# Performance work log

Measured on AMD Instinct MI355X. Metric: run time of the kernel, lower is better.

Reference implementation:

```python
"""Hybrid bidirectional encoder trunk: DEPTH interleaved post-norm (DeepNorm) layers.

Layer i uses token mixer (i mod 2) alone, and every layer is wrapped in a
macaron pair of half-step SwiGLU FFNs:
    x <- LN(alpha*x + 0.5*FFN_a(x))
    x <- LN(alpha*x + Mixer_{i mod 2}(x))
    x <- LN(alpha*x + 0.5*FFN_b(x))
Mixer 0: bidirectional S5-style grouped complex-diagonal SSM (ZOH, associative scan
         in each direction, directions summed) + D*x, GELU, full GLU.
Mixer 1: 2-D neighbourhood attention over a (ROWS x GRID_W) token grid with a
         clamped min(8,ROWS) x 16 window and learned per-head 2-D relative bias.
Input  x: (BATCH, SEQ, D_MODEL) float32.  Output: (BATCH, SEQ, D_MODEL).
"""
import math
import jax
import jax.numpy as jnp
from jax import lax
import numpy as np

D_MODEL = 2048
BATCH = 4
SEQ = 4096
DEPTH = 2

GRID_W = 64
N_HEADS = 16
HEAD_DIM = D_MODEL // N_HEADS
WIN_H = 8
WIN_W = 16
S5_GROUP = 16
S5_GROUPS = D_MODEL // S5_GROUP
S5_STATE = 64
D_FF = ((8 * D_MODEL // 3 + 127) // 128) * 128
N_MIXERS = 2
N_A = (DEPTH + 1) // 2
N_B = DEPTH // 2
ALPHA = (2 * DEPTH) ** 0.25
BETA = (8 * DEPTH) ** -0.25
LN_EPS = 1e-5
MIN_NEG_RE = -1e-4


def layer_norm(x, g, b):
    xf = x.astype(jnp.float32)
    mu = jnp.mean(xf, axis=-1, keepdims=True)
    xc = xf - mu
    var = jnp.mean(xc * xc, axis=-1, keepdims=True)
    y = xc * lax.rsqrt(var + LN_EPS) * g.astype(jnp.float32) + b.astype(jnp.float32)
    return y.astype(x.dtype)


def swiglu(x, w_gate, w_up, w_down):
    return (jax.nn.silu(x @ w_gate) * (x @ w_up)) @ w_down


def _complex_combine(left, right):
    a1r, a1i, b1r, b1i = left
    a2r, a2i, b2r, b2i = right
    ar = a2r * a1r - a2i * a1i
    ai = a2r * a1i + a2i * a1r
    br = a2r * b1r - a2i * b1i + b2r
    bi = a2r * b1i + a2i * b1r + b2i
    return (ar, ai, br, bi)


def s5_direction(u, lam_re, lam_im, log_dt, b_re, b_im, c_re, c_im, reverse):
    """u: (B, L, G, GC) f32. lam_*: (G, P). log_dt: (G,). b_*: (G, P, GC). c_*: (G, GC, P).
    Returns Re(C s_t): (B, L, G, GC)."""
    L = u.shape[1]
    lr = jnp.minimum(lam_re.astype(jnp.float32), MIN_NEG_RE)
    li = lam_im.astype(jnp.float32)
    dt = jnp.exp(log_dt.astype(jnp.float32))[:, None]
    mag = jnp.exp(lr * dt)
    lb_re = mag * jnp.cos(li * dt)
    lb_im = mag * jnp.sin(li * dt)
    den = lr * lr + li * li
    nr = lb_re - 1.0
    ni = lb_im
    f_re = (nr * lr + ni * li) / den
    f_im = (ni * lr - nr * li) / den
    br = b_re.astype(jnp.float32)
    bi = b_im.astype(jnp.float32)
    bb_re = f_re[:, :, None] * br - f_im[:, :, None] * bi
    bb_im = f_re[:, :, None] * bi + f_im[:, :, None] * br
    bu_re = jnp.einsum('blgc,gpc->blgp', u, bb_re)
    bu_im = jnp.einsum('blgc,gpc->blgp', u, bb_im)
    a_re = jnp.broadcast_to(lb_re[None, None], (1, L) + lb_re.shape)
    a_im = jnp.broadcast_to(lb_im[None, None], (1, L) + lb_im.shape)
    _, _, s_re, s_im = lax.associative_scan(
        _complex_combine, (a_re, a_im, bu_re, bu_im), reverse=reverse, axis=1)
    return (jnp.einsum('blgp,gcp->blgc', s_re, c_re.astype(jnp.float32))
            - jnp.einsum('blgp,gcp->blgc', s_im, c_im.astype(jnp.float32)))


def s5_mixer(x, lam_re, lam_im, log_dt, b_re, b_im, c_re, c_im, d_skip, w_val, w_gate):
    """x: (B, L, D). Direction-stacked params have leading axis 2 (forward, backward)."""
    Bsz, L, D = x.shape
    u = x.astype(jnp.float32).reshape(Bsz, L, S5_GROUPS, S5_GROUP)
    y_f = s5_direction(u, lam_re[0], lam_im[0], log_dt[0], b_re[0], b_im[0],
                       c_re[0], c_im[0], reverse=False)
    y_b = s5_direction(u, lam_re[1], lam_im[1], log_dt[1], b_re[1], b_im[1],
                       c_re[1], c_im[1], reverse=True)
    y = (y_f + y_b).reshape(Bsz, L, D) + d_skip.astype(jnp.float32) * x.astype(jnp.float32)
    g = jax.nn.gelu(y).astype(x.dtype)
    return (g @ w_val) * jax.nn.sigmoid(g @ w_gate)


def natten_mixer(x, w_qkv, rpb, w_out):
    """x: (B, L, D); w_qkv: (D, 3D); rpb: (H, 2*WIN_H-1, 2*WIN_W-1); w_out: (D, D)."""
    Bsz, L, D = x.shape
    rows = L // GRID_W
    kh = min(WIN_H, rows)
    qkv = (x @ w_qkv).reshape(Bsz, rows, GRID_W, 3, N_HEADS, HEAD_DIM)
    q = qkv[:, :, :, 0] * (HEAD_DIM ** -0.5)
    k = qkv[:, :, :, 1]
    v = qkv[:, :, :, 2]
    cols = np.arange(GRID_W)
    col_start = np.clip(cols - WIN_W // 2, 0, GRID_W - WIN_W)
    col_idx = col_start[:, None] + np.arange(WIN_W)[None, :]
    col_off = col_idx - cols[:, None] + (WIN_W - 1)
    win_rows = jnp.arange(kh)

    def one_row(r):
        rs = jnp.clip(r - kh // 2, 0, rows - kh)
        k_rows = lax.dynamic_slice_in_dim(k, rs, kh, axis=1)
        v_rows = lax.dynamic_slice_in_dim(v, rs, kh, axis=1)
        k_win = k_rows[:, :, col_idx]
        v_win = v_rows[:, :, col_idx]
        q_r = lax.dynamic_index_in_dim(q, r, axis=1, keepdims=False)
        s = jnp.einsum('bchd,bicjhd->bhcij', q_r, k_win).astype(jnp.float32)
        row_off = rs + win_rows - r + (WIN_H - 1)
        bias = rpb[:, row_off][:, :, col_off]
        s = s + jnp.transpose(bias, (0, 2, 1, 3)).astype(jnp.float32)[None]
        p = jax.nn.softmax(s.reshape(Bsz, N_HEADS, GRID_W, kh * WIN_W), axis=-1)
        p = p.reshape(Bsz, N_HEADS, GRID_W, kh, WIN_W).astype(v.dtype)
        return jnp.einsum('bhcij,bicjhd->bchd', p, v_win)

    out = lax.map(one_row, jnp.arange(rows))
    out = jnp.moveaxis(out, 0, 1).reshape(Bsz, L, D)
    return out @ w_out


def setup_inputs(seed: int = 0) -> dict:
    key = jax.random.key(seed)
    ks = jax.random.split(key, 20)
    D, F, G, P, GC = D_MODEL, D_FF, S5_GROUPS, S5_STATE, S5_GROUP
    x = jax.random.normal(ks[0], (BATCH, SEQ, D), jnp.float32)
    ffn_w_gate = jax.random.normal(ks[1], (DEPTH, 2, D, F), jnp.float32) * D ** -0.5
    ffn_w_up = jax.random.normal(ks[2], (DEPTH, 2, D, F), jnp.float32) * D ** -0.5
    ffn_w_down = jax.random.normal(ks[3], (DEPTH, 2, F, D), jnp.float32) * (F ** -0.5 * BETA)
    ln_g = 1.0 + 0.02 * jax.random.normal(ks[4], (DEPTH, 3, D), jnp.float32)
    ln_b = 0.02 * jax.random.normal(ks[5], (DEPTH, 3, D), jnp.float32)
    s5_lam_re = -0.5 + 0.01 * jax.random.normal(ks[6], (N_A, 2, G, P), jnp.float32)
    n_idx = jnp.arange(P, dtype=jnp.float32)
    s5_lam_im = math.pi * n_idx + 0.01 * jax.random.normal(ks[7], (N_A, 2, G, P), jnp.float32)
    s5_log_dt = jax.random.uniform(ks[8], (N_A, 2, G), jnp.float32,
                                   minval=math.log(1e-3), maxval=math.log(1e-1))
    s5_b_re = jax.random.normal(ks[9], (N_A, 2, G, P, GC), jnp.float32) * (2 * GC) ** -0.5
    s5_b_im = jax.random.normal(ks[10], (N_A, 2, G, P, GC), jnp.float32) * (2 * GC) ** -0.5
    s5_c_re = jax.random.normal(ks[11], (N_A, 2, G, GC, P), jnp.float32) * (2 * P) ** -0.5
    s5_c_im = jax.random.normal(ks[12], (N_A, 2, G, GC, P), jnp.float32) * (2 * P) ** -0.5
    s5_d = jax.random.normal(ks[13], (N_A, D), jnp.float32)
    s5_w_glu_val = jax.random.normal(ks[14], (N_A, D, D), jnp.float32) * (D ** -0.5 * BETA)
    s5_w_glu_gate = jax.random.normal(ks[15], (N_A, D, D), jnp.float32) * D ** -0.5
    na_w_qkv = jax.random.normal(ks[16], (N_B, D, 3 * D), jnp.float32) * D ** -0.5
    na_rpb = 0.02 * jax.random.normal(ks[17], (N_B, N_HEADS, 2 * WIN_H - 1, 2 * WIN_W - 1), jnp.float32)
    na_w_out = jax.random.normal(ks[18], (N_B, D, D), jnp.float32) * (D ** -0.5 * BETA)
    return {"x": x, "ffn_w_gate": ffn_w_gate, "ffn_w_up": ffn_w_up, "ffn_w_down": ffn_w_down,
            "ln_g": ln_g, "ln_b": ln_b,
            "s5_lam_re": s5_lam_re, "s5_lam_im": s5_lam_im, "s5_log_dt": s5_log_dt,
            "s5_b_re": s5_b_re, "s5_b_im": s5_b_im, "s5_c_re": s5_c_re, "s5_c_im": s5_c_im,
            "s5_d": s5_d, "s5_w_glu_val": s5_w_glu_val, "s5_w_glu_gate": s5_w_glu_gate,
            "na_w_qkv": na_w_qkv, "na_rpb": na_rpb, "na_w_out": na_w_out}


def reference(x, ffn_w_gate, ffn_w_up, ffn_w_down, ln_g, ln_b,
              s5_lam_re, s5_lam_im, s5_log_dt, s5_b_re, s5_b_im, s5_c_re, s5_c_im,
              s5_d, s5_w_glu_val, s5_w_glu_gate, na_w_qkv, na_rpb, na_w_out):
    for i in range(DEPTH):
        f1 = swiglu(x, ffn_w_gate[i, 0], ffn_w_up[i, 0], ffn_w_down[i, 0])
        x = layer_norm(ALPHA * x + 0.5 * f1, ln_g[i, 0], ln_b[i, 0])
        j = i // N_MIXERS
        if i % N_MIXERS == 0:
            m = s5_mixer(x, s5_lam_re[j], s5_lam_im[j], s5_log_dt[j], s5_b_re[j], s5_b_im[j],
                         s5_c_re[j], s5_c_im[j], s5_d[j], s5_w_glu_val[j], s5_w_glu_gate[j])
        else:
            m = natten_mixer(x, na_w_qkv[j], na_rpb[j], na_w_out[j])
        x = layer_norm(ALPHA * x + m, ln_g[i, 1], ln_b[i, 1])
        f2 = swiglu(x, ffn_w_gate[i, 1], ffn_w_up[i, 1], ffn_w_down[i, 1])
        x = layer_norm(ALPHA * x + 0.5 * f2, ln_g[i, 2], ln_b[i, 2])
    return x
```

## Files before the change

kernel.hip:

```cpp
#include <hip/hip_runtime.h>
#include <hip/hip_cooperative_groups.h>
#include <cstdio>
#include <cstdint>
namespace cg = cooperative_groups;
namespace pg8 {
#define PG8_LAS __attribute__((address_space(3)))
typedef unsigned short bf16_t;
typedef short bf16x8 __attribute__((ext_vector_type(8)));
typedef float f32x4 __attribute__((ext_vector_type(4)));
typedef unsigned u32x4 __attribute__((ext_vector_type(4)));
constexpr int BM = 256, BK = 64, HALF = 128, HTB = HALF * BK * 2  , STAGE_BYTES = 8 * HTB, NXCD = 8, WGM = 8;

__host__ __device__ __forceinline__ int lds_byte(int r, int c) { const int st = (r >> 4) * 2 + (c >> 5), rr = r & 15, cc = c & 31, ob = rr * 64 + cc * 2; return st * 1024 + (ob ^ (((ob >> 9) & 1) << 5)); }
__host__ __device__ __forceinline__ void stage_rc(int b, int& R, int& C) { const int st = b / 1024, sb = b % 1024, swz = sb ^ (((sb >> 9) & 1) << 5); R = (st >> 1) * 16 + swz / 64; C = (st & 1) * 32 + (swz % 64) / 2; }
__host__ __device__ __forceinline__ int perm32(int rho) { const int n = rho >> 4, i = rho & 15; return 8 * (i >> 2) + 4 * n + (i & 3); }

struct Unit { int pm, pn; };
struct Gemm { const bf16_t* A; const bf16_t* Bt; int M, N, K; };

struct StaticOrder {
    int nM, nN, nwg, G, c;
    __host__ __device__ void init(int M, int N, int G_, int c_) { nM = M / BM; nN = N / BM; nwg = nM * nN; G = G_; c = c_; }
    __host__ __device__ bool next(int i, Unit& u) const {
        const long L = (long)i * G + c; if (L >= nwg) return false;
        int wgid = (int)L; { const int q = nwg / NXCD, r = nwg % NXCD, xcd = wgid % NXCD, off = wgid / NXCD; wgid = (xcd < r ? xcd * (q + 1) : r * (q + 1) + (xcd - r) * q) + off; }
        const int nig = WGM * nN, gid = wgid / nig, fm = gid * WGM, gsz = (nM - fm) < WGM ? (nM - fm) : WGM;
        u.pm = fm + ((wgid % nig) % gsz); u.pn = (wgid % nig) / gsz; return true;
    }
    __device__ __forceinline__ void a_ready(const Unit&) const {}
    __device__ __forceinline__ void done(const Unit&) const {}
};

__device__ __forceinline__ unsigned cvt_pk_bf16(float lo, float hi) { unsigned r; asm volatile("v_cvt_pk_bf16_f32 %0, %1, %2" : "=v"(r) : "v"(lo), "v"(hi)); return r; }
__device__ __forceinline__ float fast_sigmoid(float v) { return __builtin_amdgcn_rcpf(1.0f + __expf(-v)); }
constexpr float ALPHA_RES = 1.41421356237309515f;

struct EpiSwiGLU {
    static constexpr bool PERM = true, AFTER_DRAIN = false, SWAP = false;
    bf16_t* H; int ldh;
    __device__ __forceinline__ void operator()(const f32x4 (&acc)[2][2][4][2], const Unit& u, int wr, int wc, int fr, int fq) const {
        const int row0 = u.pm * BM + wr * 64 + fr, col0 = u.pn * HALF + wc * 32 + 8 * fq;
#pragma unroll
        for (int ai = 0; ai < 2; ++ai)
#pragma unroll
            for (int m = 0; m < 4; ++m) {
                bf16_t* rowp = H + (size_t)(row0 + ai * HALF + m * 16) * ldh + col0;
                float o[8];
#pragma unroll
                for (int n = 0; n < 2; ++n)
#pragma unroll
                    for (int e = 0; e < 4; ++e) { const float g = acc[ai][0][m][n][e], up = acc[ai][1][m][n][e]; o[4 * n + e] = g * fast_sigmoid(g) * up; }
                u32x4 w; w.x = cvt_pk_bf16(o[0], o[1]); w.y = cvt_pk_bf16(o[2], o[3]); w.z = cvt_pk_bf16(o[4], o[5]); w.w = cvt_pk_bf16(o[6], o[7]);
                *(u32x4*)rowp = w;
                asm volatile("" ::: "memory");
            }
    }
};
struct EpiResid {
    static constexpr bool PERM = true, AFTER_DRAIN = false, SWAP = false;
    const float* xin; float* Y; float scale;
    __device__ __forceinline__ void operator()(const f32x4 (&acc)[2][2][4][2], const Unit& u, int wr, int wc, int fr, int fq) const {
        const int row0 = u.pm * BM + wr * 64 + fr, col0 = u.pn * BM + wc * 32 + 8 * fq;
#pragma unroll
        for (int ai = 0; ai < 2; ++ai)
#pragma unroll
            for (int m = 0; m < 4; ++m) {
                const size_t off = (size_t)(row0 + ai * HALF + m * 16) * 2048 + col0;
#pragma unroll
                for (int bj = 0; bj < 2; ++bj)
#pragma unroll
                    for (int n = 0; n < 2; ++n) { const f32x4 xv = *(const f32x4*)(xin + off + bj * HALF + 4 * n);
                        *(f32x4*)(Y + off + bj * HALF + 4 * n) = xv * ALPHA_RES + acc[ai][bj][m][n] * scale; }
                asm volatile("" ::: "memory");
            }
    }
};
struct EpiGLU {
    static constexpr bool PERM = true, AFTER_DRAIN = false, SWAP = false;
    const float* xin; float* Y;
    __device__ __forceinline__ void operator()(const f32x4 (&acc)[2][2][4][2], const Unit& u, int wr, int wc, int fr, int fq) const {
        const int row0 = u.pm * BM + wr * 64 + fr, col0 = u.pn * HALF + wc * 32 + 8 * fq;
#pragma unroll
        for (int ai = 0; ai < 2; ++ai)
#pragma unroll
            for (int m = 0; m < 4; ++m) {
                const size_t off = (size_t)(row0 + ai * HALF + m * 16) * 2048 + col0;
#pragma unroll
                for (int n = 0; n < 2; ++n) { const f32x4 xv = *(const f32x4*)(xin + off + 4 * n); f32x4 o;
#pragma unroll
                    for (int e = 0; e < 4; ++e) o[e] = xv[e] * ALPHA_RES + acc[ai][0][m][n][e] * fast_sigmoid(acc[ai][1][m][n][e]);
                    *(f32x4*)(Y + off + 4 * n) = o; }
                asm volatile("" ::: "memory");
            }
    }
};
struct EpiQK {
    static constexpr bool PERM = true, AFTER_DRAIN = false, SWAP = false;
    bf16_t* Q; bf16_t* K; float qscale;
    __device__ __forceinline__ void operator()(const f32x4 (&acc)[2][2][4][2], const Unit& u, int wr, int wc, int fr, int fq) const {
        const int row0 = u.pm * BM + wr * 64 + fr; int colt = u.pn * BM; bf16_t* base = Q; float sc = qscale;
        if (colt >= 2048) { colt -= 2048; base = K; sc = 1.0f; }
        const int col0 = colt + wc * 32 + 8 * fq;
#pragma unroll
        for (int ai = 0; ai < 2; ++ai)
#pragma unroll
            for (int m = 0; m < 4; ++m) {
                bf16_t* rowp = base + (size_t)(row0 + ai * HALF + m * 16) * 2048 + col0;
#pragma unroll
                for (int bj = 0; bj < 2; ++bj) { const f32x4 v0 = acc[ai][bj][m][0] * sc, v1 = acc[ai][bj][m][1] * sc;
                    u32x4 w; w.x = cvt_pk_bf16(v0[0], v0[1]); w.y = cvt_pk_bf16(v0[2], v0[3]); w.z = cvt_pk_bf16(v1[0], v1[1]); w.w = cvt_pk_bf16(v1[2], v1[3]);
                    *(u32x4*)(rowp + bj * HALF) = w; }
            }
    }
};
struct EpiVT {
    static constexpr bool PERM = false, AFTER_DRAIN = false, SWAP = true;
    bf16_t* VT;
    __device__ __forceinline__ void operator()(const f32x4 (&acc)[2][2][4][2], const Unit& u, int wr, int wc, int fr, int fq) const {
        typedef unsigned u32x2 __attribute__((ext_vector_type(2)));
        const int tok0 = u.pm * BM + wr * 64 + 4 * fq, col0 = u.pn * BM + wc * 32 + fr;
#pragma unroll
        for (int bj = 0; bj < 2; ++bj)
#pragma unroll
            for (int n = 0; n < 2; ++n) {
                bf16_t* cp = VT + (size_t)(col0 + bj * HALF + n * 16) * 16384 + tok0;
#pragma unroll
                for (int ai = 0; ai < 2; ++ai)
#pragma unroll
                    for (int m = 0; m < 4; ++m) { const f32x4 v = acc[ai][bj][m][n]; u32x2 w; w.x = cvt_pk_bf16(v[0], v[1]); w.y = cvt_pk_bf16(v[2], v[3]);
                        *(u32x2*)(cp + ai * HALF + m * 16) = w; }
            }
    }
};


template <class Epi, class Sched, bool ALIGN_EPI = false, bool SP2 = false>
__device__ __forceinline__ void gemm_phase(PG8_LAS unsigned char* lds, const Gemm g, const Sched& S, const Epi& E) {
    int tid_opaque = threadIdx.x; asm volatile("" : "+v"(tid_opaque));
    const int tid = tid_opaque, wid = __builtin_amdgcn_readfirstlane(tid >> 6), lane = tid & 63, wr = wid >> 2, wc = wid & 3, fr = lane & 15, fq = lane >> 4;
    const int K = g.K, nt = K / BK;
    unsigned voffA[2], voffB[2];
#pragma unroll
    for (int i = 0; i < 2; ++i) { int R, C; stage_rc(tid * 16 + i * 8192, R, C); const int Rb = Epi::PERM ? ((R & ~31) + perm32(R & 31)) : R;
        voffA[i] = (unsigned)(R * K + C) * 2u; voffB[i] = (unsigned)(Rb * K + C) * 2u; }
    const size_t kstep = (size_t)(BK * 2);
    const size_t hstep = (size_t)HALF * K * 2;
// ... 89 lines not shown
                    for (int n = 0; n < 2; ++n) acc[a][b][m][n] = (f32x4){0.f, 0.f, 0.f, 0.f};
        cur = nxt; cA = nA; cB = nB; ++ui;
        if constexpr (ALIGN_EPI) { if (wr == 1) PG8_BAR; }
    }
    PG8_WAIT_V(0);
    if constexpr (!ALIGN_EPI) { if (wr == 0) PG8_BAR; }
    PG8_BAR;
    if constexpr (Epi::AFTER_DRAIN) { E.fused(acc, cur, wr, wc, fr, fq, lds, wid, lane); S.done(cur); }
#undef PG8_SA
#undef PG8_SB
#undef PG8_STAGE
#undef PG8_LDA
#undef PG8_LDB
#undef PG8_MMA
#undef PG8_WAIT_V
#undef PG8_WAIT_L
#undef PG8_BAR
#undef PG8_SCHED
}
}

#define LAS __attribute__((address_space(3)))
typedef unsigned short bf16;
typedef float f32x4 __attribute__((ext_vector_type(4)));
typedef float f32x2 __attribute__((ext_vector_type(2)));
typedef short bf16x8 __attribute__((ext_vector_type(8)));
typedef short bf16x4 __attribute__((ext_vector_type(4)));
typedef unsigned u32x4 __attribute__((ext_vector_type(4)));
typedef unsigned u32x2 __attribute__((ext_vector_type(2)));

constexpr int NWAVES = 8, NTHREADS = 512;
constexpr int M = 16384, DM = 2048, FF = 5504, SEQ = 4096, NBATCH = 4, NH = 16, HD = 128;
constexpr float LN_EPS = 1e-5f;
constexpr int LDS_BYTES = 147456;
constexpr size_t SZ_WGU = (size_t)2 * FF * DM * 2, SZ_WD = (size_t)DM * FF * 2;
constexpr size_t WS_WGU = 0;
constexpr size_t WS_WD = WS_WGU + 4 * SZ_WGU;
constexpr size_t WS_WGLU = WS_WD + 4 * SZ_WD;
constexpr size_t WS_WQKV = WS_WGLU + (size_t)2 * DM * DM * 2;
constexpr size_t WS_WOUT = WS_WQKV + (size_t)3 * DM * DM * 2;
constexpr size_t WS_XB = WS_WOUT + (size_t)DM * DM * 2;
constexpr size_t WS_H = WS_XB + (size_t)M * DM * 2;
constexpr size_t WS_E = WS_H + (size_t)M * FF * 2;
constexpr size_t WS_END = WS_E + (size_t)M * DM * 4;
static_assert((size_t)M * DM * 4 <= (size_t)M * FF * 2, "Yf / Q|K fit in the h region");

__device__ __forceinline__ float wave_sum(float v) {
#pragma unroll
    for (int o = 1; o < 64; o <<= 1) v += __shfl_xor(v, o);
    return v;
}
__device__ __forceinline__ unsigned pk2(float lo, float hi) { return pg8::cvt_pk_bf16(lo, hi); }

__device__ __forceinline__ void conv_item(const float* W, int K, int N, bf16* WT, int mode, LAS float* scr, int item, int lane) {
    const int nblk = N / 32, kb = item / nblk, nb = item % nblk, k0 = 64 * kb, n0 = 32 * nb;
#pragma unroll
    for (int i = 0; i < 8; ++i) { const int kk = 8 * i + (lane >> 3), c4 = (lane & 7) * 4;
        const f32x4 v = *(const f32x4*)(W + (size_t)(k0 + kk) * N + n0 + c4);
        scr[kk * 33 + c4 + 0] = v[0]; scr[kk * 33 + c4 + 1] = v[1]; scr[kk * 33 + c4 + 2] = v[2]; scr[kk * 33 + c4 + 3] = v[3]; }
    asm volatile("s_waitcnt lgkmcnt(0)" ::: "memory");
    const int drow0 = (mode == 0) ? n0 : (256 * (n0 / 128) + (n0 % 128) + (mode == 2 ? 128 : 0));
    const int c = lane & 7;
#pragma unroll
    for (int j = 0; j < 4; ++j) { const int n = (lane >> 3) + 8 * j; const LAS float* s = scr + (8 * c) * 33 + n;
        u32x4 o; o.x = pk2(s[0 * 33], s[1 * 33]); o.y = pk2(s[2 * 33], s[3 * 33]); o.z = pk2(s[4 * 33], s[5 * 33]); o.w = pk2(s[6 * 33], s[7 * 33]);
        *(u32x4*)(WT + (size_t)(drow0 + n) * K + k0 + 8 * c) = o; }
    asm volatile("s_waitcnt lgkmcnt(0)" ::: "memory");
}
__device__ __forceinline__ void conv_matrix(const float* W, int K, int N, bf16* WT, int mode, LAS float* scr, int gw, int ngw, int lane) {
    const int nitems = (K / 64) * (N / 32);
    for (int it = gw; it < nitems; it += ngw) conv_item(W, K, N, WT, mode, scr, it, lane);
}

__device__ __forceinline__ void ln_phase(float* X, const float* g, const float* b, bf16* xb, int gw, int ngw, int lane) {
    for (int row = gw; row < M; row += ngw) {
        f32x4* xr = (f32x4*)(X + (size_t)row * DM) + lane;
        f32x4 v[8]; float s = 0.f;
#pragma unroll
        for (int j = 0; j < 8; ++j) { v[j] = xr[64 * j]; s += (v[j][0] + v[j][1]) + (v[j][2] + v[j][3]); }
        const float mean = wave_sum(s) * (1.f / DM); float s2 = 0.f;
#pragma unroll
        for (int j = 0; j < 8; ++j) { v[j] = v[j] - mean; s2 += (v[j][0] * v[j][0] + v[j][1] * v[j][1]) + (v[j][2] * v[j][2] + v[j][3] * v[j][3]); }
        const float rstd = 1.f / sqrtf(wave_sum(s2) * (1.f / DM) + LN_EPS);
        u32x2* o8 = (u32x2*)(xb + (size_t)row * DM) + lane;
#pragma unroll
        for (int j = 0; j < 8; ++j) { const f32x4 gv = ((const f32x4*)g)[lane + 64 * j], bv = ((const f32x4*)b)[lane + 64 * j];
            const f32x4 y = v[j] * rstd * gv + bv; xr[64 * j] = y;
            u32x2 w; w.x = pk2(y[0], y[1]); w.y = pk2(y[2], y[3]); o8[64 * j] = w; }
    }
}

__device__ __forceinline__ void s5_phase(const bf16* xb, const float* lam_re, const float* lam_im, const float* log_dt, const float* b_re, const float* b_im,
                                         const float* c_re, const float* c_im, float* Yf, float* Yb, LAS unsigned char* lds, int wave, int lane) {
    if (wave >= 4) return;
    LAS float* BU = (LAS float*)(lds + wave * 25600);
    LAS unsigned* SS = (LAS unsigned*)(lds + wave * 25600 + 16896);
    const int n = lane & 15, g4 = lane >> 4;
    for (int task = blockIdx.x * 4 + wave; task < 1024; task += gridDim.x * 4) {
        const int dir = task & 1, g = (task >> 1) & 127, b = task >> 8, dg = dir * 128 + g;
        const float dt = expf(log_dt[dg]);
        float lbr, lbi;
        { const float lr = fminf(lam_re[dg * 64 + lane], -1e-4f), li = lam_im[dg * 64 + lane]; const float mag = expf(lr * dt); lbr = mag * cosf(li * dt); lbi = mag * sinf(li * dt); }
        bf16x4 Bf[8];
#pragma unroll
        for (int nt = 0; nt < 8; ++nt) {
            const int p = 8 * nt + (n >> 1), part = n & 1;
            const float lr = fminf(lam_re[dg * 64 + p], -1e-4f), li = lam_im[dg * 64 + p]; const float mag = expf(lr * dt);
            const float pr = mag * cosf(li * dt), pi = mag * sinf(li * dt), den = lr * lr + li * li, nr = pr - 1.0f, ni = pi;
            const float fre = (nr * lr + ni * li) / den, fim = (ni * lr - nr * li) / den;
            const f32x4 br = *(const f32x4*)(b_re + ((size_t)dg * 64 + p) * 16 + 4 * g4), bi = *(const f32x4*)(b_im + ((size_t)dg * 64 + p) * 16 + 4 * g4);
            const f32x4 v = part == 0 ? (br * fre - bi * fim) : (bi * fre + br * fim);
            const unsigned w0 = pk2(v[0], v[1]), w1 = pk2(v[2], v[3]);
            Bf[nt] = __builtin_bit_cast(bf16x4, (u32x2){w0, w1});
        }
        bf16x8 Cf[4];
#pragma unroll
        for (int kc = 0; kc < 4; ++kc) {
            float cv[8];
#pragma unroll
            for (int e = 0; e < 8; ++e) { const int p = 16 * kc + 4 * g4 + (e >> 1); const size_t ci = ((size_t)dg * 16 + n) * 64 + p; cv[e] = (e & 1) ? -c_im[ci] : c_re[ci]; }
            Cf[kc] = __builtin_bit_cast(bf16x8, (u32x4){pk2(cv[0], cv[1]), pk2(cv[2], cv[3]), pk2(cv[4], cv[5]), pk2(cv[6], cv[7])});
        }
        float s_re = 0.f, s_im = 0.f;
        const bf16* xrow = xb + (size_t)b * SEQ * DM + g * 16 + 4 * g4;
        float* Y = (dir ? Yb : Yf) + (size_t)b * SEQ * DM + g * 16 + n;
        int t0 = dir ? SEQ - 32 : 0;
        u32x2 a0 = *(const u32x2*)(xrow + (size_t)(t0 + n) * DM), a1 = *(const u32x2*)(xrow + (size_t)(t0 + 16 + n) * DM);
        for (int ci = 0; ci < SEQ / 32; ++ci) {
            t0 = dir ? SEQ - 32 * (ci + 1) : 32 * ci;
            const bf16x4 A0 = __builtin_bit_cast(bf16x4, a0), A1 = __builtin_bit_cast(bf16x4, a1);
            if (ci + 1 < SEQ / 32) { const int tn = dir ? t0 - 32 : t0 + 32; a0 = *(const u32x2*)(xrow + (size_t)(tn + n) * DM); a1 = *(const u32x2*)(xrow + (size_t)(tn + 16 + n) * DM); }
#pragma unroll
            for (int nt = 0; nt < 8; ++nt) {
                const f32x4 z = {0.f, 0.f, 0.f, 0.f};
                const f32x4 d0 = __builtin_amdgcn_mfma_f32_16x16x16bf16_1k(A0, Bf[nt], z, 0, 0, 0);
                const f32x4 d1 = __builtin_amdgcn_mfma_f32_16x16x16bf16_1k(A1, Bf[nt], z, 0, 0, 0);
#pragma unroll
                for (int j = 0; j < 4; ++j) { BU[(4 * g4 + j) * 132 + 16 * nt + n] = d0[j]; BU[(16 + 4 * g4 + j) * 132 + 16 * nt + n] = d1[j]; }
            }
#pragma unroll
            for (int step = 0; step < 32; ++step) {
                const int t = dir ? 31 - step : step;
                const f32x2 bu = *(const LAS f32x2*)(BU + t * 132 + 2 * lane);
                const float nr = __builtin_fmaf(lbr, s_re, __builtin_fmaf(-lbi, s_im, bu[0]));
                const float ni = __builtin_fmaf(lbr, s_im, __builtin_fmaf(lbi, s_re, bu[1]));
                s_re = nr; s_im = ni;
                SS[t * 68 + lane] = pk2(nr, ni);
            }
#pragma unroll
            for (int tt = 0; tt < 2; ++tt) {
                f32x4 acc = {0.f, 0.f, 0.f, 0.f};
#pragma unroll
                for (int kc = 0; kc < 4; ++kc) { const bf16x8 A = *(const LAS bf16x8*)(SS + (16 * tt + n) * 68 + 16 * kc + 4 * g4); acc = __builtin_amdgcn_mfma_f32_16x16x32_bf16(A, Cf[kc], acc, 0, 0, 0); }
#pragma unroll
                for (int j = 0; j < 4; ++j) Y[(size_t)(t0 + 16 * tt + 4 * g4 + j) * DM] = acc[j];
            }
        }
    }
}

__device__ __forceinline__ void natten_phase(const bf16* Q, const bf16* K, const bf16* VT, bf16* O, const float* rpb, LAS unsigned char* lds, int tid, int wave, int lane) {
    LAS float* RP = (LAS float*)lds;
    for (int i = tid; i < 16 * 465; i += NTHREADS) RP[i] = rpb[i];
    __syncthreads();
    const int n = lane & 15, g4 = lane >> 4;
    const int ntask = 16384, per = (ntask + gridDim.x - 1) / gridDim.x;
    for (int i = wave; i < per; i += NWAVES) {
        const int task = blockIdx.x * per + i; if (task >= ntask) break;
        const int cg_ = task & 3, r = (task >> 2) & 63, h = (task >> 8) & 15, b = task >> 12;
        const int rs = min(max(r - 4, 0), 56), cbase = min(max(16 * cg_ - 8, 0), 32);
        const size_t tokb = (size_t)b * SEQ;
        const bf16* qp = Q + (tokb + r * 64 + cg_ * 16 + n) * DM + h * HD + 8 * g4;
        bf16x8 qf[4];
#pragma unroll
        for (int kc = 0; kc < 4; ++kc) qf[kc] = *(const bf16x8*)(qp + 32 * kc);
        f32x4 s[16];
#pragma unroll
        for (int j = 0; j < 16; ++j) {
            const bf16* kp = K + (tokb + (rs + (j >> 1)) * 64 + cbase + 16 * (j & 1) + n) * DM + h * HD + 8 * g4;
            f32x4 acc = {0.f, 0.f, 0.f, 0.f};
#pragma unroll
            for (int kc = 0; kc < 4; ++kc) { const bf16x8 kf = *(const bf16x8*)(kp + 32 * kc); acc = __builtin_amdgcn_mfma_f32_16x16x32_bf16(kf, qf[kc], acc, 0, 0, 0); }
            s[j] = acc;
        }
        const int c = 16 * cg_ + n, cs = min(max(c - 8, 0), 48);
        const LAS float* rph = RP + h * 465;
        float mx = -1e30f;
#pragma unroll
        for (int j = 0; j < 16; ++j) {
            const int rowoff = rs + (j >> 1) - r + 7;
#pragma unroll
            for (int e = 0; e < 4; ++e) {
                const int kcol = cbase + 16 * (j & 1) + 4 * g4 + e; const bool valid = (kcol >= cs) && (kcol < cs + 16);
                const int coff = min(max(kcol - c + 15, 0), 30);
                const float v = valid ? s[j][e] + rph[rowoff * 31 + coff] : -1e30f;
                s[j][e] = v; mx = fmaxf(mx, v);
            }
        }
        mx = fmaxf(mx, __shfl_xor(mx, 16)); mx = fmaxf(mx, __shfl_xor(mx, 32));
        float sum = 0.f;
#pragma unroll
        for (int j = 0; j < 16; ++j)
#pragma unroll
            for (int e = 0; e < 4; ++e) { const float p = __expf(s[j][e] - mx); s[j][e] = p; sum += p; }
        sum += __shfl_xor(sum, 16); sum += __shfl_xor(sum, 32);
        const float inv = 1.0f / sum;
        f32x4 o[8];
#pragma unroll
        for (int mt = 0; mt < 8; ++mt) o[mt] = (f32x4){0.f, 0.f, 0.f, 0.f};
#pragma unroll
        for (int jj = 0; jj < 8; ++jj) {
            const bf16x8 pf = __builtin_bit_cast(bf16x8, (u32x4){pk2(s[2 * jj][0], s[2 * jj][1]), pk2(s[2 * jj][2], s[2 * jj][3]), pk2(s[2 * jj + 1][0], s[2 * jj + 1][1]), pk2(s[2 * jj + 1][2], s[2 * jj + 1][3])});
            const bf16* vp = VT + (size_t)(h * HD + n) * M + tokb + (rs + jj) * 64 + cbase + 4 * g4;
#pragma unroll
            for (int mt = 0; mt < 8; ++mt) {
                const u32x2 lo = *(const u32x2*)(vp + (size_t)(16 * mt) * M), hi = *(const u32x2*)(vp + (size_t)(16 * mt) * M + 16);
                const bf16x8 vf = __builtin_bit_cast(bf16x8, (u32x4){lo.x, lo.y, hi.x, hi.y});
                o[mt] = __builtin_amdgcn_mfma_f32_16x16x32_bf16(vf, pf, o[mt], 0, 0, 0);
            }
        }
        bf16* op = O + (tokb + r * 64 + cg_ * 16 + n) * DM + h * HD + 4 * g4;
#pragma unroll
        for (int mt = 0; mt < 8; ++mt) { u32x2 w; w.x = pk2(o[mt][0] * inv, o[mt][1] * inv); w.y = pk2(o[mt][2] * inv, o[mt][3] * inv); *(u32x2*)(op + 16 * mt) = w; }
    }
}

struct Args { const float* in[19]; float* out; unsigned char* ws; int ph_lo, ph_hi; };
constexpr int N_PHASES = 21;
#ifndef DIS_S5
#define DIS_S5 0
#endif
#ifndef DIS_ATT
#define DIS_ATT 0
#endif
#ifndef DIS_GEMM
#define DIS_GEMM 0
#endif
#ifndef GEMM_MASK
#define GEMM_MASK 0xff
#endif
#ifndef MK_PER_PHASE
#define MK_PER_PHASE 0
#endif

__global__ void __launch_bounds__(NTHREADS, 2) mega_fwd(Args args) {
    extern __shared__ __attribute__((aligned(16))) unsigned char lds_raw[];
    LAS unsigned char* lds = (LAS unsigned char*)lds_raw;
    const int tid = threadIdx.x, lane = tid & 63, wave = __builtin_amdgcn_readfirstlane(tid >> 6);
    const int G = gridDim.x, gw = blockIdx.x * NWAVES + wave, ngw = G * NWAVES;
    unsigned char* ws = args.ws;
    const float* x_in = args.in[0];
    float* out = args.out;
    bf16* Wgu = (bf16*)(ws + WS_WGU); bf16* Wd = (bf16*)(ws + WS_WD); bf16* Wglu = (bf16*)(ws + WS_WGLU); bf16* Wqkv = (bf16*)(ws + WS_WQKV); bf16* Wout = (bf16*)(ws + WS_WOUT);
    bf16* XB = (bf16*)(ws + WS_XB); bf16* HB = (bf16*)(ws + WS_H);
    float* Yf = (float*)(ws + WS_H); float* Yb = (float*)(ws + WS_E);
    bf16* Qb = (bf16*)(ws + WS_H); bf16* Kb = Qb + (size_t)M * DM; bf16* VT = (bf16*)(ws + WS_E); bf16* Ob = VT + (size_t)M * DM;
    const int lo = args.ph_lo, hi = args.ph_hi;
    int pid = 0;
#define RUN() (lo <= pid && pid < hi)
#if MK_PER_PHASE
#define END_PHASE() do { ++pid; } while (0)
#else
#define END_PHASE() do { if (lo <= pid && pid + 1 < hi) cg::this_grid().sync(); ++pid; } while (0)
#endif

    if (RUN()) {
        LAS float* scr = (LAS float*)(lds + wave * 16384);
        for (int f = 0; f < 4; ++f) {
            conv_matrix(args.in[1] + (size_t)f * DM * FF, DM, FF, Wgu + (size_t)f * 2 * FF * DM, 1, scr, gw, ngw, lane);
            conv_matrix(args.in[2] + (size_t)f * DM * FF, DM, FF, Wgu + (size_t)f * 2 * FF * DM, 2, scr, gw, ngw, lane);
            conv_matrix(args.in[3] + (size_t)f * FF * DM, FF, DM, Wd + (size_t)f * DM * FF, 0, scr, gw, ngw, lane);
        }
        conv_matrix(args.in[14], DM, DM, Wglu, 1, scr, gw, ngw, lane);
        conv_matrix(args.in[15], DM, DM, Wglu, 2, scr, gw, ngw, lane);
        conv_matrix(args.in[16], DM, 3 * DM, Wqkv, 0, scr, gw, ngw, lane);
        conv_matrix(args.in[18], DM, DM, Wout, 0, scr, gw, ngw, lane);
        for (size_t i = (size_t)blockIdx.x * NTHREADS + tid; i < (size_t)M * DM / 8; i += (size_t)G * NTHREADS) {
            const f32x4 v0 = ((const f32x4*)x_in)[2 * i], v1 = ((const f32x4*)x_in)[2 * i + 1];
            u32x4 w; w.x = pk2(v0[0], v0[1]); w.y = pk2(v0[2], v0[3]); w.z = pk2(v1[0], v1[1]); w.w = pk2(v1[2], v1[3]);
            ((u32x4*)XB)[i] = w;
        }
    }
    END_PHASE();

    {
        if (RUN()) {
            pg8::Gemm g{XB, Wgu + (size_t)0 * 2 * FF * DM, M, 2 * FF, DM}; pg8::StaticOrder S; S.init(M, 2 * FF, G, (int)blockIdx.x);
            pg8::EpiSwiGLU E{HB, FF};
            if (!DIS_GEMM && ((GEMM_MASK >> 0) & 1)) pg8::gemm_phase<pg8::EpiSwiGLU, pg8::StaticOrder, true, true>(lds, g, S, E);
        }
        END_PHASE();
        if (RUN()) {
            pg8::Gemm g{HB, Wd + (size_t)0 * DM * FF, M, DM, FF}; pg8::StaticOrder S; S.init(M, DM, G, (int)blockIdx.x);
            pg8::EpiResid E{x_in, out, 0.5f};
            if (!DIS_GEMM && ((GEMM_MASK >> 1) & 1)) pg8::gemm_phase<pg8::EpiResid, pg8::StaticOrder, true, true>(lds, g, S, E);
        }
        END_PHASE();
        if (RUN()) { const int li = 0; ln_phase(out, args.in[4] + li * DM, args.in[5] + li * DM, XB, gw, ngw, lane); }
        END_PHASE();

    }
    {
            if (RUN() && !DIS_S5) s5_phase(XB, args.in[6], args.in[7], args.in[8], args.in[9], args.in[10], args.in[11], args.in[12], Yf, Yb, lds, wave, lane);
            END_PHASE();
            if (RUN()) {
                const float* dsk = args.in[13];
                for (size_t i = (size_t)blockIdx.x * NTHREADS + tid; i < (size_t)M * DM / 4; i += (size_t)G * NTHREADS) {
                    const f32x4 a = ((const f32x4*)Yf)[i], bb = ((const f32x4*)Yb)[i], xv = ((const f32x4*)out)[i], dv = ((const f32x4*)dsk)[i & (DM / 4 - 1)];
                    const f32x4 y = a + bb + dv * xv; float gq[4];
#pragma unroll
                    for (int e = 0; e < 4; ++e) { const float t = y[e], z = 1.5957691216057308f * (t + 0.044715f * t * t * t); gq[e] = t * pg8::fast_sigmoid(z); }
                    u32x2 w; w.x = pk2(gq[0], gq[1]); w.y = pk2(gq[2], gq[3]); ((u32x2*)XB)[i] = w;
                }
            }
            END_PHASE();
            if (RUN()) {
                pg8::Gemm g{XB, Wglu, M, 2 * DM, DM}; pg8::StaticOrder S; S.init(M, 2 * DM, G, (int)blockIdx.x);
                pg8::EpiGLU E{out, out};
                if (!DIS_GEMM && ((GEMM_MASK >> 2) & 1)) pg8::gemm_phase<pg8::EpiGLU, pg8::StaticOrder, true, true>(lds, g, S, E);
            }
            END_PHASE();
            if (RUN()) ln_phase(out, args.in[4] + 1 * DM, args.in[5] + 1 * DM, XB, gw, ngw, lane);
            END_PHASE();
            }
    {
        if (RUN()) {
            pg8::Gemm g{XB, Wgu + (size_t)1 * 2 * FF * DM, M, 2 * FF, DM}; pg8::StaticOrder S; S.init(M, 2 * FF, G, (int)blockIdx.x);
            pg8::EpiSwiGLU E{HB, FF};
            if (!DIS_GEMM && ((GEMM_MASK >> 0) & 1)) pg8::gemm_phase<pg8::EpiSwiGLU, pg8::StaticOrder, true, true>(lds, g, S, E);
        }
        END_PHASE();
        if (RUN()) {
            pg8::Gemm g{HB, Wd + (size_t)1 * DM * FF, M, DM, FF}; pg8::StaticOrder S; S.init(M, DM, G, (int)blockIdx.x);
            pg8::EpiResid E{out, out, 0.5f};
            if (!DIS_GEMM && ((GEMM_MASK >> 1) & 1)) pg8::gemm_phase<pg8::EpiResid, pg8::StaticOrder, true, true>(lds, g, S, E);
        }
        END_PHASE();
        if (RUN()) { const int li = 2; ln_phase(out, args.in[4] + li * DM, args.in[5] + li * DM, XB, gw, ngw, lane); }
        END_PHASE();

    }
    {
        if (RUN()) {
            pg8::Gemm g{XB, Wgu + (size_t)2 * 2 * FF * DM, M, 2 * FF, DM}; pg8::StaticOrder S; S.init(M, 2 * FF, G, (int)blockIdx.x);
            pg8::EpiSwiGLU E{HB, FF};
            if (!DIS_GEMM && ((GEMM_MASK >> 0) & 1)) pg8::gemm_phase<pg8::EpiSwiGLU, pg8::StaticOrder, true, true>(lds, g, S, E);
        }
        END_PHASE();
        if (RUN()) {
            pg8::Gemm g{HB, Wd + (size_t)2 * DM * FF, M, DM, FF}; pg8::StaticOrder S; S.init(M, DM, G, (int)blockIdx.x);
            pg8::EpiResid E{out, out, 0.5f};
            if (!DIS_GEMM && ((GEMM_MASK >> 1) & 1)) pg8::gemm_phase<pg8::EpiResid, pg8::StaticOrder, true, true>(lds, g, S, E);
        }
        END_PHASE();
        if (RUN()) { const int li = 3; ln_phase(out, args.in[4] + li * DM, args.in[5] + li * DM, XB, gw, ngw, lane); }
        END_PHASE();
// ... 69 lines not shown
```

Before: 6.288 ms.

## Overlap weight conversion with S5 scan, LDS-stage NATTEN K/V, batch epilogue loads

Weight conversion now transposes in registers without an LDS scratch pass and uses non-temporal, double-issued loads. Phase 0 converts only the first FFN and GLU weights; the remaining FFN, QKV and output weights are converted by the four waves that were idle during the S5 scan phase. NATTEN now stages K/V tiles for a head pair through double-buffered LDS with register prefetch instead of reading them directly from global memory. Residual and GLU epilogues batch their loads before their stores, the S5 scan preloads BU values into registers, and unused REP_* repetition macros (default 1) are added.

```diff
diff --git a/kernel.hip b/kernel.hip
--- a/kernel.hip
+++ b/kernel.hip
@@ -52,7 +52,6 @@
                     for (int e = 0; e < 4; ++e) { const float g = acc[ai][0][m][n][e], up = acc[ai][1][m][n][e]; o[4 * n + e] = g * fast_sigmoid(g) * up; }
                 u32x4 w; w.x = cvt_pk_bf16(o[0], o[1]); w.y = cvt_pk_bf16(o[2], o[3]); w.z = cvt_pk_bf16(o[4], o[5]); w.w = cvt_pk_bf16(o[6], o[7]);
                 *(u32x4*)rowp = w;
-                asm volatile("" ::: "memory");
             }
     }
 };
@@ -62,17 +61,22 @@
     __device__ __forceinline__ void operator()(const f32x4 (&acc)[2][2][4][2], const Unit& u, int wr, int wc, int fr, int fq) const {
         const int row0 = u.pm * BM + wr * 64 + fr, col0 = u.pn * BM + wc * 32 + 8 * fq;
 #pragma unroll
-        for (int ai = 0; ai < 2; ++ai)
-#pragma unroll
-            for (int m = 0; m < 4; ++m) {
-                const size_t off = (size_t)(row0 + ai * HALF + m * 16) * 2048 + col0;
+        for (int ai = 0; ai < 2; ++ai) {
+            f32x4 xv[4][2][2];
+#pragma unroll
+            for (int m = 0; m < 4; ++m) { const size_t off = (size_t)(row0 + ai * HALF + m * 16) * 2048 + col0;
 #pragma unroll
                 for (int bj = 0; bj < 2; ++bj)
 #pragma unroll
-                    for (int n = 0; n < 2; ++n) { const f32x4 xv = *(const f32x4*)(xin + off + bj * HALF + 4 * n);
-                        *(f32x4*)(Y + off + bj * HALF + 4 * n) = xv * ALPHA_RES + acc[ai][bj][m][n] * scale; }
-                asm volatile("" ::: "memory");
-            }
+                    for (int n = 0; n < 2; ++n) xv[m][bj][n] = *(const f32x4*)(xin + off + bj * HALF + 4 * n); }
+#pragma unroll
+            for (int m = 0; m < 4; ++m) { const size_t off = (size_t)(row0 + ai * HALF + m * 16) * 2048 + col0;
+#pragma unroll
+                for (int bj = 0; bj < 2; ++bj)
+#pragma unroll
+                    for (int n = 0; n < 2; ++n) *(f32x4*)(Y + off + bj * HALF + 4 * n) = xv[m][bj][n] * ALPHA_RES + acc[ai][bj][m][n] * scale; }
+            asm volatile("" ::: "memory");
+        }
     }
 };
 struct EpiGLU {
@@ -81,17 +85,21 @@
     __device__ __forceinline__ void operator()(const f32x4 (&acc)[2][2][4][2], const Unit& u, int wr, int wc, int fr, int fq) const {
         const int row0 = u.pm * BM + wr * 64 + fr, col0 = u.pn * HALF + wc * 32 + 8 * fq;
 #pragma unroll
-        for (int ai = 0; ai < 2; ++ai)
-#pragma unroll
-            for (int m = 0; m < 4; ++m) {
-                const size_t off = (size_t)(row0 + ai * HALF + m * 16) * 2048 + col0;
-#pragma unroll
-                for (int n = 0; n < 2; ++n) { const f32x4 xv = *(const f32x4*)(xin + off + 4 * n); f32x4 o;
-#pragma unroll
-                    for (int e = 0; e < 4; ++e) o[e] = xv[e] * ALPHA_RES + acc[ai][0][m][n][e] * fast_sigmoid(acc[ai][1][m][n][e]);
-                    *(f32x4*)(Y + off + 4 * n) = o; }
-                asm volatile("" ::: "memory");
-            }
+        for (int ai = 0; ai < 2; ++ai) {
+            f32x4 xv[4][2];
+#pragma unroll
+            for (int m = 0; m < 4; ++m)
+#pragma unroll
+                for (int n = 0; n < 2; ++n) xv[m][n] = *(const f32x4*)(xin + (size_t)(row0 + ai * HALF + m * 16) * 2048 + col0 + 4 * n);
+#pragma unroll
+            for (int m = 0; m < 4; ++m)
+#pragma unroll
+                for (int n = 0; n < 2; ++n) { f32x4 o;
+#pragma unroll
+                    for (int e = 0; e < 4; ++e) o[e] = xv[m][n][e] * ALPHA_RES + acc[ai][0][m][n][e] * fast_sigmoid(acc[ai][1][m][n][e]);
+                    *(f32x4*)(Y + (size_t)(row0 + ai * HALF + m * 16) * 2048 + col0 + 4 * n) = o; }
+            asm volatile("" ::: "memory");
+        }
     }
 };
 struct EpiQK {
@@ -287,24 +295,29 @@
 }
 __device__ __forceinline__ unsigned pk2(float lo, float hi) { return pg8::cvt_pk_bf16(lo, hi); }
 
-__device__ __forceinline__ void conv_item(const float* W, int K, int N, bf16* WT, int mode, LAS float* scr, int item, int lane) {
-    const int nblk = N / 32, kb = item / nblk, nb = item % nblk, k0 = 64 * kb, n0 = 32 * nb;
-#pragma unroll
-    for (int i = 0; i < 8; ++i) { const int kk = 8 * i + (lane >> 3), c4 = (lane & 7) * 4;
-        const f32x4 v = *(const f32x4*)(W + (size_t)(k0 + kk) * N + n0 + c4);
-        scr[kk * 33 + c4 + 0] = v[0]; scr[kk * 33 + c4 + 1] = v[1]; scr[kk * 33 + c4 + 2] = v[2]; scr[kk * 33 + c4 + 3] = v[3]; }
-    asm volatile("s_waitcnt lgkmcnt(0)" ::: "memory");
+__device__ __forceinline__ void conv_load(const float* __restrict__ W, int N, int item, int lane, f32x4 (&v)[8]) {
+    const int nblk = N / 32, kb = item / nblk, nb = item % nblk;
+    const float* p = W + (size_t)(64 * kb + 8 * (lane >> 3)) * N + 32 * nb + 4 * (lane & 7);
+#pragma unroll
+    for (int i = 0; i < 8; ++i) v[i] = __builtin_nontemporal_load((const f32x4*)(p + (size_t)i * N));
+}
+__device__ __forceinline__ void conv_store(bf16* __restrict__ WT, int K, int N, int mode, int item, int lane, const f32x4 (&v)[8]) {
+    const int nblk = N / 32, kb = item / nblk, nb = item % nblk, n0 = 32 * nb;
     const int drow0 = (mode == 0) ? n0 : (256 * (n0 / 128) + (n0 % 128) + (mode == 2 ? 128 : 0));
-    const int c = lane & 7;
-#pragma unroll
-    for (int j = 0; j < 4; ++j) { const int n = (lane >> 3) + 8 * j; const LAS float* s = scr + (8 * c) * 33 + n;
-        u32x4 o; o.x = pk2(s[0 * 33], s[1 * 33]); o.y = pk2(s[2 * 33], s[3 * 33]); o.z = pk2(s[4 * 33], s[5 * 33]); o.w = pk2(s[6 * 33], s[7 * 33]);
-        *(u32x4*)(WT + (size_t)(drow0 + n) * K + k0 + 8 * c) = o; }
-    asm volatile("s_waitcnt lgkmcnt(0)" ::: "memory");
-}
-__device__ __forceinline__ void conv_matrix(const float* W, int K, int N, bf16* WT, int mode, LAS float* scr, int gw, int ngw, int lane) {
+    bf16* q = WT + (size_t)(drow0 + 4 * (lane & 7)) * K + 64 * kb + 8 * (lane >> 3);
+#pragma unroll
+    for (int e = 0; e < 4; ++e) { u32x4 o; o.x = pk2(v[0][e], v[1][e]); o.y = pk2(v[2][e], v[3][e]); o.z = pk2(v[4][e], v[5][e]); o.w = pk2(v[6][e], v[7][e]);
+        *(u32x4*)(q + (size_t)e * K) = o; }
+}
+__device__ __forceinline__ void conv_matrix(const float* __restrict__ W, int K, int N, bf16* __restrict__ WT, int mode, int gw, int ngw, int lane) {
     const int nitems = (K / 64) * (N / 32);
-    for (int it = gw; it < nitems; it += ngw) conv_item(W, K, N, WT, mode, scr, it, lane);
+    int it = gw;
+    for (; it + ngw < nitems; it += 2 * ngw) {
+        f32x4 v0[8], v1[8];
+        conv_load(W, N, it, lane, v0); conv_load(W, N, it + ngw, lane, v1);
+        conv_store(WT, K, N, mode, it, lane, v0); conv_store(WT, K, N, mode, it + ngw, lane, v1);
+    }
+    if (it < nitems) { f32x4 v0[8]; conv_load(W, N, it, lane, v0); conv_store(WT, K, N, mode, it, lane, v0); }
 }
 
 __device__ __forceinline__ void ln_phase(float* X, const float* g, const float* b, bf16* xb, int gw, int ngw, int lane) {
@@ -327,7 +340,6 @@
 
 __device__ __forceinline__ void s5_phase(const bf16* xb, const float* lam_re, const float* lam_im, const float* log_dt, const float* b_re, const float* b_im,
                                          const float* c_re, const float* c_im, float* Yf, float* Yb, LAS unsigned char* lds, int wave, int lane) {
-    if (wave >= 4) return;
     LAS float* BU = (LAS float*)(lds + wave * 25600);
     LAS unsigned* SS = (LAS unsigned*)(lds + wave * 25600 + 16896);
     const int n = lane & 15, g4 = lane >> 4;
@@ -373,12 +385,14 @@
 #pragma unroll
                 for (int j = 0; j < 4; ++j) { BU[(4 * g4 + j) * 132 + 16 * nt + n] = d0[j]; BU[(16 + 4 * g4 + j) * 132 + 16 * nt + n] = d1[j]; }
             }
+            f32x2 buv[32];
+#pragma unroll
+            for (int step = 0; step < 32; ++step) { const int t = dir ? 31 - step : step; buv[step] = *(const LAS f32x2*)(BU + t * 132 + 2 * lane); }
 #pragma unroll
             for (int step = 0; step < 32; ++step) {
                 const int t = dir ? 31 - step : step;
-                const f32x2 bu = *(const LAS f32x2*)(BU + t * 132 + 2 * lane);
-                const float nr = __builtin_fmaf(lbr, s_re, __builtin_fmaf(-lbi, s_im, bu[0]));
-                const float ni = __builtin_fmaf(lbr, s_im, __builtin_fmaf(lbi, s_re, bu[1]));
+                const float nr = __builtin_fmaf(lbr, s_re, __builtin_fmaf(-lbi, s_im, buv[step][0]));
+                const float ni = __builtin_fmaf(lbr, s_im, __builtin_fmaf(lbi, s_re, buv[step][1]));
                 s_re = nr; s_im = ni;
                 SS[t * 68 + lane] = pk2(nr, ni);
             }
@@ -394,69 +408,96 @@
     }
 }
 
+#define NA_BAR() do { asm volatile("s_waitcnt lgkmcnt(0)" ::: "memory"); __builtin_amdgcn_s_barrier(); asm volatile("" ::: "memory"); } while (0)
 __device__ __forceinline__ void natten_phase(const bf16* Q, const bf16* K, const bf16* VT, bf16* O, const float* rpb, LAS unsigned char* lds, int tid, int wave, int lane) {
-    LAS float* RP = (LAS float*)lds;
+    constexpr int BUF = 36864, KH = 17408, VH = 18432;
+    LAS float* RP = (LAS float*)(lds + 2 * BUF + 1024);
     for (int i = tid; i < 16 * 465; i += NTHREADS) RP[i] = rpb[i];
-    __syncthreads();
-    const int n = lane & 15, g4 = lane >> 4;
-    const int ntask = 16384, per = (ntask + gridDim.x - 1) / gridDim.x;
-    for (int i = wave; i < per; i += NWAVES) {
-        const int task = blockIdx.x * per + i; if (task >= ntask) break;
-        const int cg_ = task & 3, r = (task >> 2) & 63, h = (task >> 8) & 15, b = task >> 12;
+    const int n = lane & 15, g4 = lane >> 4, hsel = wave >> 2, cg_ = wave & 3;
+    const int nunits = NBATCH * 64 * 8, per = (nunits + gridDim.x - 1) / gridDim.x;
+    int ksrc[4], kdst[4], vsrc[4], vdst[4];
+#pragma unroll
+    for (int q = 0; q < 4; ++q) { const int idx = tid + NTHREADS * q;
+        ksrc[q] = ((idx >> 4) & 63) * DM + (idx >> 10) * HD + (idx & 15) * 8; kdst[q] = (idx >> 10) * KH + ((idx >> 4) & 63) * 272 + (idx & 15) * 16;
+        vsrc[q] = ((idx >> 10) * HD + ((idx >> 3) & 127)) * M + (idx & 7) * 8; vdst[q] = (idx >> 10) * VH + ((idx >> 3) & 127) * 144 + (idx & 7) * 16; }
+    NA_BAR();
+    for (int it = 0; it < per; ++it) {
+        const int unit = blockIdx.x * per + it; if (unit >= nunits) break;
+        const int r = unit & 63, hp = (unit >> 6) & 7, b = unit >> 9, h = 2 * hp + hsel;
         const int rs = min(max(r - 4, 0), 56), cbase = min(max(16 * cg_ - 8, 0), 32);
         const size_t tokb = (size_t)b * SEQ;
+        const bf16* Kg = K + (tokb + rs * 64) * DM + 2 * hp * HD;
+        const bf16* Vg = VT + (size_t)(2 * hp * HD) * M + tokb + rs * 64;
+        u32x4 pre[3][4];
+#define NA_LOAD(st) do { if ((st) < 8) { _Pragma("unroll") for (int q = 0; q < 4; ++q) pre[(st) % 3][q] = *(const u32x4*)(Kg + (size_t)(st) * 64 * DM + ksrc[q]); } \
+                         else { _Pragma("unroll") for (int q = 0; q < 4; ++q) pre[(st) % 3][q] = *(const u32x4*)(Vg + ((st) - 8) * 64 + vsrc[q]); } } while (0)
+#define NA_WRITE(st) do { LAS unsigned char* wb = lds + ((st) & 1) * BUF; if ((st) < 8) { _Pragma("unroll") for (int q = 0; q < 4; ++q) *(LAS u32x4*)(wb + kdst[q]) = pre[(st) % 3][q]; } \
+                          else { _Pragma("unroll") for (int q = 0; q < 4; ++q) *(LAS u32x4*)(wb + vdst[q]) = pre[(st) % 3][q]; } } while (0)
+        NA_LOAD(0); NA_LOAD(1);
         const bf16* qp = Q + (tokb + r * 64 + cg_ * 16 + n) * DM + h * HD + 8 * g4;
         bf16x8 qf[4];
 #pragma unroll
         for (int kc = 0; kc < 4; ++kc) qf[kc] = *(const bf16x8*)(qp + 32 * kc);
-        f32x4 s[16];
-#pragma unroll
-        for (int j = 0; j < 16; ++j) {
-            const bf16* kp = K + (tokb + (rs + (j >> 1)) * 64 + cbase + 16 * (j & 1) + n) * DM + h * HD + 8 * g4;
-            f32x4 acc = {0.f, 0.f, 0.f, 0.f};
-#pragma unroll
-            for (int kc = 0; kc < 4; ++kc) { const bf16x8 kf = *(const bf16x8*)(kp + 32 * kc); acc = __builtin_amdgcn_mfma_f32_16x16x32_bf16(kf, qf[kc], acc, 0, 0, 0); }
-            s[j] = acc;
-        }
-        const int c = 16 * cg_ + n, cs = min(max(c - 8, 0), 48);
-        const LAS float* rph = RP + h * 465;
-        float mx = -1e30f;
-#pragma unroll
-        for (int j = 0; j < 16; ++j) {
-            const int rowoff = rs + (j >> 1) - r + 7;
-#pragma unroll
-            for (int e = 0; e < 4; ++e) {
-                const int kcol = cbase + 16 * (j & 1) + 4 * g4 + e; const bool valid = (kcol >= cs) && (kcol < cs + 16);
-                const int coff = min(max(kcol - c + 15, 0), 30);
-                const float v = valid ? s[j][e] + rph[rowoff * 31 + coff] : -1e30f;
-                s[j][e] = v; mx = fmaxf(mx, v);
-            }
-        }
-        mx = fmaxf(mx, __shfl_xor(mx, 16)); mx = fmaxf(mx, __shfl_xor(mx, 32));
-        float sum = 0.f;
-#pragma unroll
-        for (int j = 0; j < 16; ++j)
-#pragma unroll
-            for (int e = 0; e < 4; ++e) { const float p = __expf(s[j][e] - mx); s[j][e] = p; sum += p; }
-        sum += __shfl_xor(sum, 16); sum += __shfl_xor(sum, 32);
-        const float inv = 1.0f / sum;
-        f32x4 o[8];
+        NA_WRITE(0); NA_BAR(); NA_LOAD(2);
+        f32x4 s[16]; f32x4 o[8]; float inv = 1.f;
 #pragma unroll
         for (int mt = 0; mt < 8; ++mt) o[mt] = (f32x4){0.f, 0.f, 0.f, 0.f};
 #pragma unroll
-        for (int jj = 0; jj < 8; ++jj) {
-            const bf16x8 pf = __builtin_bit_cast(bf16x8, (u32x4){pk2(s[2 * jj][0], s[2 * jj][1]), pk2(s[2 * jj][2], s[2 * jj][3]), pk2(s[2 * jj + 1][0], s[2 * jj + 1][1]), pk2(s[2 * jj + 1][2], s[2 * jj + 1][3])});
-            const bf16* vp = VT + (size_t)(h * HD + n) * M + tokb + (rs + jj) * 64 + cbase + 4 * g4;
-#pragma unroll
-            for (int mt = 0; mt < 8; ++mt) {
-                const u32x2 lo = *(const u32x2*)(vp + (size_t)(16 * mt) * M), hi = *(const u32x2*)(vp + (size_t)(16 * mt) * M + 16);
-                const bf16x8 vf = __builtin_bit_cast(bf16x8, (u32x4){lo.x, lo.y, hi.x, hi.y});
-                o[mt] = __builtin_amdgcn_mfma_f32_16x16x32_bf16(vf, pf, o[mt], 0, 0, 0);
-            }
+        for (int st = 0; st < 16; ++st) {
+            const LAS unsigned char* rb = lds + (st & 1) * BUF;
+            if (st < 8) {
+#pragma unroll
+                for (int half = 0; half < 2; ++half) {
+                    const LAS unsigned char* kp = rb + hsel * KH + (cbase + 16 * half + n) * 272 + 16 * g4;
+                    f32x4 acc = {0.f, 0.f, 0.f, 0.f};
+#pragma unroll
+                    for (int kc = 0; kc < 4; ++kc) { const bf16x8 kf = *(const LAS bf16x8*)(kp + 64 * kc); acc = __builtin_amdgcn_mfma_f32_16x16x32_bf16(kf, qf[kc], acc, 0, 0, 0); }
+                    s[2 * st + half] = acc;
+                }
+            } else {
+                if (st == 8) {
+                    const int c = 16 * cg_ + n, cs = min(max(c - 8, 0), 48);
+                    const LAS float* rph = RP + h * 465;
+                    float mx = -1e30f;
+#pragma unroll
+                    for (int j = 0; j < 16; ++j) {
+                        const int rowoff = rs + (j >> 1) - r + 7;
+#pragma unroll
+                        for (int e = 0; e < 4; ++e) {
+                            const int kcol = cbase + 16 * (j & 1) + 4 * g4 + e; const bool valid = (kcol >= cs) && (kcol < cs + 16);
+                            const int coff = min(max(kcol - c + 15, 0), 30);
+                            const float v = valid ? s[j][e] + rph[rowoff * 31 + coff] : -1e30f;
+                            s[j][e] = v; mx = fmaxf(mx, v);
+                        }
+                    }
+                    mx = fmaxf(mx, __shfl_xor(mx, 16)); mx = fmaxf(mx, __shfl_xor(mx, 32));
+                    float sum = 0.f;
+#pragma unroll
+                    for (int j = 0; j < 16; ++j)
+#pragma unroll
+                        for (int e = 0; e < 4; ++e) { const float p = __expf(s[j][e] - mx); s[j][e] = p; sum += p; }
+                    sum += __shfl_xor(sum, 16); sum += __shfl_xor(sum, 32);
+                    inv = 1.0f / sum;
+                }
+                const int jj = st - 8;
+                const bf16x8 pf = __builtin_bit_cast(bf16x8, (u32x4){pk2(s[2 * jj][0], s[2 * jj][1]), pk2(s[2 * jj][2], s[2 * jj][3]), pk2(s[2 * jj + 1][0], s[2 * jj + 1][1]), pk2(s[2 * jj + 1][2], s[2 * jj + 1][3])});
+                const LAS unsigned char* vp = rb + hsel * VH + n * 144 + (cbase + 4 * g4) * 2;
+#pragma unroll
+                for (int mt = 0; mt < 8; ++mt) {
+                    const u32x2 lo = *(const LAS u32x2*)(vp + mt * 16 * 144), hi = *(const LAS u32x2*)(vp + mt * 16 * 144 + 32);
+                    const bf16x8 vf = __builtin_bit_cast(bf16x8, (u32x4){lo.x, lo.y, hi.x, hi.y});
+                    o[mt] = __builtin_amdgcn_mfma_f32_16x16x32_bf16(vf, pf, o[mt], 0, 0, 0);
+                }
+            }
+            if (st + 1 < 16) NA_WRITE(st + 1);
+            NA_BAR();
+            if (st + 3 < 16) NA_LOAD(st + 3);
         }
         bf16* op = O + (tokb + r * 64 + cg_ * 16 + n) * DM + h * HD + 4 * g4;
 #pragma unroll
         for (int mt = 0; mt < 8; ++mt) { u32x2 w; w.x = pk2(o[mt][0] * inv, o[mt][1] * inv); w.y = pk2(o[mt][2] * inv, o[mt][3] * inv); *(u32x2*)(op + 16 * mt) = w; }
+#undef NA_LOAD
+#undef NA_WRITE
     }
 }
 
@@ -473,6 +514,15 @@
 #endif
 #ifndef GEMM_MASK
 #define GEMM_MASK 0xff
+#endif
+#ifndef REP_S5
+#define REP_S5 1
+#endif
+#ifndef REP_ATT
+#define REP_ATT 1
+#endif
+#ifndef REP_P0
+#define REP_P0 1
 #endif
 #ifndef MK_PER_PHASE
 #define MK_PER_PHASE 0
@@ -499,17 +549,12 @@
 #define END_PHASE() do { if (lo <= pid && pid + 1 < hi) cg::this_grid().sync(); ++pid; } while (0)
 #endif
 
-    if (RUN()) {
-        LAS float* scr = (LAS float*)(lds + wave * 16384);
-        for (int f = 0; f < 4; ++f) {
-            conv_matrix(args.in[1] + (size_t)f * DM * FF, DM, FF, Wgu + (size_t)f * 2 * FF * DM, 1, scr, gw, ngw, lane);
-            conv_matrix(args.in[2] + (size_t)f * DM * FF, DM, FF, Wgu + (size_t)f * 2 * FF * DM, 2, scr, gw, ngw, lane);
-            conv_matrix(args.in[3] + (size_t)f * FF * DM, FF, DM, Wd + (size_t)f * DM * FF, 0, scr, gw, ngw, lane);
-        }
-        conv_matrix(args.in[14], DM, DM, Wglu, 1, scr, gw, ngw, lane);
-        conv_matrix(args.in[15], DM, DM, Wglu, 2, scr, gw, ngw, lane);
-        conv_matrix(args.in[16], DM, 3 * DM, Wqkv, 0, scr, gw, ngw, lane);
-        conv_matrix(args.in[18], DM, DM, Wout, 0, scr, gw, ngw, lane);
+    if (RUN()) for (int rep_ = 0; rep_ < REP_P0; ++rep_) {
+        conv_matrix(args.in[1], DM, FF, Wgu, 1, gw, ngw, lane);
+        conv_matrix(args.in[2], DM, FF, Wgu, 2, gw, ngw, lane);
+        conv_matrix(args.in[3], FF, DM, Wd, 0, gw, ngw, lane);
+        conv_matrix(args.in[14], DM, DM, Wglu, 1, gw, ngw, lane);
+        conv_matrix(args.in[15], DM, DM, Wglu, 2, gw, ngw, lane);
         for (size_t i = (size_t)blockIdx.x * NTHREADS + tid; i < (size_t)M * DM / 8; i += (size_t)G * NTHREADS) {
             const f32x4 v0 = ((const f32x4*)x_in)[2 * i], v1 = ((const f32x4*)x_in)[2 * i + 1];
             u32x4 w; w.x = pk2(v0[0], v0[1]); w.y = pk2(v0[2], v0[3]); w.z = pk2(v1[0], v1[1]); w.w = pk2(v1[2], v1[3]);
@@ -536,7 +581,20 @@
 
     }
     {
-            if (RUN() && !DIS_S5) s5_phase(XB, args.in[6], args.in[7], args.in[8], args.in[9], args.in[10], args.in[11], args.in[12], Yf, Yb, lds, wave, lane);
+            if (RUN()) {
+                if (wave < 4) s5_phase(XB, args.in[6], args.in[7], args.in[8], args.in[9], args.in[10], args.in[11], args.in[12], Yf, Yb, lds, wave, lane);
+                else {
+                    const int gw4 = blockIdx.x * 4 + (wave - 4), ngw4 = G * 4;
+#pragma unroll 1
+                    for (int f = 1; f < 4; ++f) {
+                        conv_matrix(args.in[1] + (size_t)f * DM * FF, DM, FF, Wgu + (size_t)f * 2 * FF * DM, 1, gw4, ngw4, lane);
+                        conv_matrix(args.in[2] + (size_t)f * DM * FF, DM, FF, Wgu + (size_t)f * 2 * FF * DM, 2, gw4, ngw4, lane);
+                        conv_matrix(args.in[3] + (size_t)f * FF * DM, FF, DM, Wd + (size_t)f * DM * FF, 0, gw4, ngw4, lane);
+                    }
+                    conv_matrix(args.in[16], DM, 3 * DM, Wqkv, 0, gw4, ngw4, lane);
+                    conv_matrix(args.in[18], DM, DM, Wout, 0, gw4, ngw4, lane);
+                }
+            }
             END_PHASE();
             if (RUN()) {
                 const float* dsk = args.in[13];
```

After: 5.885 ms. 1.07x faster.
